# Kernel optimization log

Measured on AMD Instinct MI355X. Metric: run time of the kernel, lower is better.

## Reference

```python
"""One inference step (1 layer) of a hybrid decoder: parallel branches [A: LongNet-style
dilated sliding-window attention (3 head groups), B: chunked causal gMLP spatial gating]
merged by per-channel sigmoid gates, then a squared-ReLU MLP, all with sandwich RMSNorm.
NoPE.

Inputs:
  x_prompt       (BATCH, SEQ, D_MODEL)        positions 0..SEQ-1
  x_sample       (DEC_BATCH, DEC_SEQ, D_MODEL) positions PAST_LEN..PAST_LEN+DEC_SEQ-1
  cache_kv_w128  (DEPTH, DEC_BATCH, min(128, PAST_LEN), 2, 4, 64)   window buffer, [k, v]
  cache_kv_w512  (DEPTH, DEC_BATCH, min(512, PAST_LEN), 2, 4, 64)
  cache_kv_w2048 (DEPTH, DEC_BATCH, min(2048, PAST_LEN), 2, 4, 64)
  weights with a leading DEPTH axis.
Returns the tuple
  (y_prompt        (BATCH, SEQ, D_MODEL),
   y_sample        (DEC_BATCH, DEC_SEQ, D_MODEL),
   kv_w128_prompt  (DEPTH, BATCH, min(128, SEQ), 2, 4, 64),
   kv_w512_prompt  (DEPTH, BATCH, min(512, SEQ), 2, 4, 64),
   kv_w2048_prompt (DEPTH, BATCH, min(2048, SEQ), 2, 4, 64),
   kv_w128_sample  (DEPTH, DEC_BATCH, DEC_SEQ, 2, 4, 64),   new rows to append to the buffer
   kv_w512_sample  (DEPTH, DEC_BATCH, DEC_SEQ, 2, 4, 64),
   kv_w2048_sample (DEPTH, DEC_BATCH, DEC_SEQ, 2, 4, 64),
   sg_v_sample     (DEPTH, DEC_BATCH, DEC_SEQ, 512))        normalised gMLP gate rows of the open chunk
"""
import jax
import jax.numpy as jnp
from jax import lax


D_MODEL = 1024
BATCH = 8
SEQ = 2048
DEPTH = 1
DEC_BATCH = 128
DEC_SEQ = 4
PAST_LEN = 2048

HEAD_DIM = 64
HEADS_PER_GROUP = 4
DIL_GROUPS = ((128, 1), (512, 4), (2048, 16))
N_DGROUPS = len(DIL_GROUPS)
ATTN_WIDTH = N_DGROUPS * HEADS_PER_GROUP * HEAD_DIM
COMB_WIDTH = HEADS_PER_GROUP * HEAD_DIM
BLOCK = 128
CHUNK = 128
SG_GROUPS = 4
SG_WIDTH = 512
SG_GROUP_DIM = SG_WIDTH // SG_GROUPS
D_FF = 4 * D_MODEL
IN_WIDTH = 3 * ATTN_WIDTH + 2 * SG_WIDTH + 2 * D_MODEL
EPS = 1e-6
NEG = -1e30
SCALE = HEAD_DIM ** -0.5


def rms_norm(x, g):
    xf = x.astype(jnp.float32)
    y = xf * lax.rsqrt(jnp.mean(xf * xf, axis=-1, keepdims=True) + EPS)
    return (y * g.astype(jnp.float32)).astype(x.dtype)


def layer_norm(x, g, b):
    xf = x.astype(jnp.float32)
    mu = jnp.mean(xf, axis=-1, keepdims=True)
    var = jnp.mean(jnp.square(xf - mu), axis=-1, keepdims=True)
    y = (xf - mu) * lax.rsqrt(var + EPS)
    return (y * g.astype(jnp.float32) + b.astype(jnp.float32)).astype(x.dtype)


def project_inputs(h, w_in, b_gate):
    p = h @ w_in
    a = ATTN_WIDTH
    zs = 3 * a
    gs = zs + 2 * SG_WIDTH
    heads = h.shape[:-1] + (N_DGROUPS, HEADS_PER_GROUP, HEAD_DIM)
    q = p[..., :a].reshape(heads)
    k = p[..., a:2 * a].reshape(heads)
    v = p[..., 2 * a:zs].reshape(heads)
    z = jax.nn.gelu(p[..., zs:gs], approximate=False)
    gates = jax.nn.sigmoid((p[..., gs:] + b_gate).astype(jnp.float32)).astype(h.dtype)
    return q, k, v, z[..., :SG_WIDTH], z[..., SG_WIDTH:], gates[..., :D_MODEL], gates[..., D_MODEL:]


def banded_attention(q, k, v, reach):
    n, L, H, hd = q.shape
    nb = -(-L // BLOCK)
    lp = nb * BLOCK
    qb = jnp.pad(q, ((0, 0), (0, lp - L), (0, 0), (0, 0))).reshape(n, nb, BLOCK, H, hd)

    def key_blocks(t):
        tp = jnp.pad(t, ((0, 0), (BLOCK, lp - L), (0, 0), (0, 0))).reshape(n, nb + 1, BLOCK, H, hd)
        return jnp.concatenate([tp[:, :-1], tp[:, 1:]], axis=2)

    kb, vb = key_blocks(k), key_blocks(v)
    s = jnp.einsum('nbqhd,nbkhd->nbhqk', qb, kb).astype(jnp.float32) * SCALE
    qi = jnp.arange(BLOCK)[:, None]
    ki = jnp.arange(2 * BLOCK)[None, :]
    dist = qi + BLOCK - ki
    kpos = (jnp.arange(nb)[:, None, None] - 1) * BLOCK + ki[None]
    mask = (dist >= 0) & (dist <= reach) & (kpos >= 0)
    s = jnp.where(mask[None, :, None], s, NEG)
    lse = jax.nn.logsumexp(s, axis=-1)
    p = jnp.exp(s - lse[..., None]).astype(v.dtype)
    o = jnp.einsum('nbhqk,nbkhd->nbqhd', p, vb).reshape(n, lp, H, hd)[:, :L]
    lse = lse.transpose(0, 1, 3, 2).reshape(n, lp, H)[:, :L]
    return o, lse


def dilated_group_prompt(q, k, v, window, dil):
    b, s, H, hd = q.shape
    L = s // dil

    def to_res(t):
        return t.reshape(b, L, dil, H, hd).transpose(0, 2, 1, 3, 4).reshape(b * dil, L, H, hd)

    o, lse = banded_attention(to_res(q), to_res(k), to_res(v), window // dil)
    o = o.reshape(b, dil, L, H, hd).transpose(0, 2, 1, 3, 4).reshape(b, s, H, hd)
    lse = lse.reshape(b, dil, L, H).transpose(0, 2, 1, 3).reshape(b, s, H)
    return o, lse


def dilated_group_sample(q, k, v, buf, window, dil):
    t = q.shape[1]
    wb = buf.shape[1]
    kc = jnp.concatenate([buf[:, :, 0], k], axis=1)
    vc = jnp.concatenate([buf[:, :, 1], v], axis=1)
    n_keys = window // dil + 1
    idx = wb + jnp.arange(t)[:, None] - dil * jnp.arange(n_keys)[None, :]
    valid = idx >= 0
    idx = jnp.maximum(idx, 0)
    kg = kc[:, idx]
    vg = vc[:, idx]
    s = jnp.einsum('bthd,btjhd->bhtj', q, kg).astype(jnp.float32) * SCALE
    s = jnp.where(valid[None, None], s, NEG)
    lse = jax.nn.logsumexp(s, axis=-1)
    p = jnp.exp(s - lse[..., None]).astype(v.dtype)
    o = jnp.einsum('bhtj,btjhd->bthd', p, vg)
    return o, lse.transpose(0, 2, 1)


def merge_dilations(outs, lses):
    alpha = jax.nn.softmax(jnp.stack(lses, 0), axis=0).astype(outs[0].dtype)
    o = jnp.einsum('gbsh,gbshd->bshd', alpha, jnp.stack(outs, 0))
    return o.reshape(o.shape[:2] + (COMB_WIDTH,))


def spatial_gate_prompt(z1, z2, ln_z_g, ln_z_b, w_spatial, b_spatial):
    b, s, _ = z1.shape
    zn = layer_norm(z2, ln_z_g, ln_z_b).reshape(b, s // CHUNK, CHUNK, SG_GROUPS, SG_GROUP_DIM)
    mix = jnp.einsum('gts,bcsgk->bctgk', jnp.tril(w_spatial), zn) + b_spatial.T[:, :, None]
    return z1 * mix.reshape(b, s, SG_WIDTH)


def spatial_gate_sample(z1, z2, ln_z_g, ln_z_b, w_spatial, b_spatial):
    b, t, _ = z1.shape
    zn = layer_norm(z2, ln_z_g, ln_z_b)
    zg = zn.reshape(b, t, SG_GROUPS, SG_GROUP_DIM)
    mix = jnp.einsum('gts,bsgk->btgk', jnp.tril(w_spatial)[:, :t, :t], zg) + b_spatial[:, :t].T[:, :, None]
    return z1 * mix.reshape(b, t, SG_WIDTH), zn


def run_layer(x, bufs, norm_pre_mix, w_in, b_gate, ln_z_g, ln_z_b, w_spatial, b_spatial,
              w_ao, w_bo, w_out, norm_post_mix, norm_pre_ffn, w_up, w_down, norm_post_ffn):
    h = rms_norm(x, norm_pre_mix)
    q, k, v, z1, z2, g_a, g_b = project_inputs(h, w_in, b_gate)
    outs, lses, kv_new = [], [], []
    for gi, (win, dil) in enumerate(DIL_GROUPS):
        qg, kg, vg = q[:, :, gi], k[:, :, gi], v[:, :, gi]
        if bufs is None:
            o, lse = dilated_group_prompt(qg, kg, vg, win, dil)
            keep = min(win, x.shape[1])
            kv_new.append(jnp.stack([kg[:, -keep:], vg[:, -keep:]], axis=2))
        else:
            o, lse = dilated_group_sample(qg, kg, vg, bufs[gi], win, dil)
            kv_new.append(jnp.stack([kg, vg], axis=2))
        outs.append(o)
        lses.append(lse)
    o_a = merge_dilations(outs, lses)
    if bufs is None:
        o_b = spatial_gate_prompt(z1, z2, ln_z_g, ln_z_b, w_spatial, b_spatial)
        sg_new = None
    else:
        o_b, sg_new = spatial_gate_sample(z1, z2, ln_z_g, ln_z_b, w_spatial, b_spatial)
    merged = g_a * (o_a @ w_ao) + g_b * (o_b @ w_bo)
    x = x + rms_norm(merged @ w_out, norm_post_mix)
    h2 = rms_norm(x, norm_pre_ffn)
    f = jnp.square(jax.nn.relu(h2 @ w_up)) @ w_down
    x = x + rms_norm(f, norm_post_ffn)
    return x, kv_new, sg_new


def setup_inputs(seed: int = 0) -> dict:
    key = jax.random.key(seed)
    ks = jax.random.split(key, 24)
    f32 = jnp.float32

    def nrm(k, shape, scale):
        return jax.random.normal(k, shape, f32) * scale

    def gain(k, n):
        return 1.0 + 0.05 * jax.random.normal(k, (DEPTH, n), f32)

    def cache(k, win):
        return nrm(k, (DEPTH, DEC_BATCH, min(win, PAST_LEN), 2, HEADS_PER_GROUP, HEAD_DIM), 1.0)

    return {
        'x_prompt': nrm(ks[0], (BATCH, SEQ, D_MODEL), 1.0),
        'x_sample': nrm(ks[1], (DEC_BATCH, DEC_SEQ, D_MODEL), 1.0),
        'cache_kv_w128': cache(ks[2], DIL_GROUPS[0][0]),
        'cache_kv_w512': cache(ks[3], DIL_GROUPS[1][0]),
        'cache_kv_w2048': cache(ks[4], DIL_GROUPS[2][0]),
        'norm_pre_mix': gain(ks[5], D_MODEL),
        'w_in': nrm(ks[6], (DEPTH, D_MODEL, IN_WIDTH), D_MODEL ** -0.5),
        'b_gate': nrm(ks[7], (DEPTH, 2 * D_MODEL), 0.02),
        'ln_z_g': gain(ks[8], SG_WIDTH),
        'ln_z_b': nrm(ks[9], (DEPTH, SG_WIDTH), 0.02),
        'w_spatial': nrm(ks[10], (DEPTH, SG_GROUPS, CHUNK, CHUNK), CHUNK ** -0.5),
        'b_spatial': 1.0 + nrm(ks[11], (DEPTH, SG_GROUPS, CHUNK), 0.1),
        'w_ao': nrm(ks[12], (DEPTH, COMB_WIDTH, D_MODEL), COMB_WIDTH ** -0.5),
        'w_bo': nrm(ks[13], (DEPTH, SG_WIDTH, D_MODEL), SG_WIDTH ** -0.5),
        'w_out': nrm(ks[14], (DEPTH, D_MODEL, D_MODEL), D_MODEL ** -0.5),
        'norm_post_mix': gain(ks[15], D_MODEL),
        'norm_pre_ffn': gain(ks[16], D_MODEL),
        'w_up': nrm(ks[17], (DEPTH, D_MODEL, D_FF), D_MODEL ** -0.5),
        'w_down': nrm(ks[18], (DEPTH, D_FF, D_MODEL), D_FF ** -0.5),
        'norm_post_ffn': gain(ks[19], D_MODEL),
    }


def reference(x_prompt, x_sample, cache_kv_w128, cache_kv_w512, cache_kv_w2048,
              norm_pre_mix, w_in, b_gate, ln_z_g, ln_z_b, w_spatial, b_spatial,
              w_ao, w_bo, w_out, norm_post_mix, norm_pre_ffn, w_up, w_down, norm_post_ffn):
    y_p, y_s = x_prompt, x_sample
    kv_p = [[] for _ in DIL_GROUPS]
    kv_s = [[] for _ in DIL_GROUPS]
    sg_s = []
    for l in range(DEPTH):
        weights = (norm_pre_mix[l], w_in[l], b_gate[l], ln_z_g[l], ln_z_b[l], w_spatial[l],
                   b_spatial[l], w_ao[l], w_bo[l], w_out[l], norm_post_mix[l], norm_pre_ffn[l],
                   w_up[l], w_down[l], norm_post_ffn[l])
        y_p, kvp, _ = run_layer(y_p, None, *weights)
        bufs = (cache_kv_w128[l], cache_kv_w512[l], cache_kv_w2048[l])
        y_s, kvs, sgn = run_layer(y_s, bufs, *weights)
        for gi in range(N_DGROUPS):
            kv_p[gi].append(kvp[gi])
            kv_s[gi].append(kvs[gi])
        sg_s.append(sgn)
    return (y_p, y_s,
            jnp.stack(kv_p[0]), jnp.stack(kv_p[1]), jnp.stack(kv_p[2]),
            jnp.stack(kv_s[0]), jnp.stack(kv_s[1]), jnp.stack(kv_s[2]),
            jnp.stack(sg_s))
```

## Files before the change

### kernel.hip

```cpp
#include <hip/hip_runtime.h>
#include <hip/hip_cooperative_groups.h>
#include <cstdio>
#include <cstdint>
namespace cg = cooperative_groups;
namespace pg8 {
#define PG8_LAS __attribute__((address_space(3)))
typedef unsigned short bf16_t;
typedef short bf16x8 __attribute__((ext_vector_type(8)));
typedef float f32x4 __attribute__((ext_vector_type(4)));
typedef unsigned u32x4 __attribute__((ext_vector_type(4)));
constexpr int BM = 256, BK = 64, HALF = 128, HTB = HALF * BK * 2  , STAGE_BYTES = 8 * HTB, NXCD = 8, WGM = 8;

__host__ __device__ __forceinline__ int lds_byte(int r, int c) { const int st = (r >> 4) * 2 + (c >> 5), rr = r & 15, cc = c & 31, ob = rr * 64 + cc * 2; return st * 1024 + (ob ^ (((ob >> 9) & 1) << 5)); }
__host__ __device__ __forceinline__ void stage_rc(int b, int& R, int& C) { const int st = b / 1024, sb = b % 1024, swz = sb ^ (((sb >> 9) & 1) << 5); R = (st >> 1) * 16 + swz / 64; C = (st & 1) * 32 + (swz % 64) / 2; }
__host__ __device__ __forceinline__ int perm32(int rho) { const int n = rho >> 4, i = rho & 15; return 8 * (i >> 2) + 4 * n + (i & 3); }

struct Unit { int pm, pn; };
struct Gemm { const bf16_t* A; const bf16_t* Bt; int M, N, K; };

struct StaticOrder {
    int nM, nN, nwg, G, c;
    __host__ __device__ void init(int M, int N, int G_, int c_) { nM = M / BM; nN = N / BM; nwg = nM * nN; G = G_; c = c_; }
    __host__ __device__ bool next(int i, Unit& u) const {
        const long L = (long)i * G + c; if (L >= nwg) return false;
        int wgid = (int)L; { const int q = nwg / NXCD, r = nwg % NXCD, xcd = wgid % NXCD, off = wgid / NXCD; wgid = (xcd < r ? xcd * (q + 1) : r * (q + 1) + (xcd - r) * q) + off; }
        const int nig = WGM * nN, gid = wgid / nig, fm = gid * WGM, gsz = (nM - fm) < WGM ? (nM - fm) : WGM;
        u.pm = fm + ((wgid % nig) % gsz); u.pn = (wgid % nig) / gsz; return true;
    }
    __device__ __forceinline__ void a_ready(const Unit&) const {}
    __device__ __forceinline__ void done(const Unit&) const {}
};
__device__ __forceinline__ unsigned cvt_pk_bf16(float lo, float hi) { unsigned r; asm volatile("v_cvt_pk_bf16_f32 %0, %1, %2" : "=v"(r) : "v"(lo), "v"(hi)); return r; }
typedef float f32x2 __attribute__((ext_vector_type(2)));
template <class Epi, class Sched, bool ALIGN_EPI = false, bool SP2 = false>
__device__ __forceinline__ void gemm_phase(PG8_LAS unsigned char* lds, const Gemm g, const Sched& S, const Epi& E) {
    int tid_ = threadIdx.x; asm volatile("" : "+v"(tid_));
    const int tid = tid_, wid = __builtin_amdgcn_readfirstlane(tid >> 6), lane = tid & 63, wr = wid >> 2, wc = wid & 3, fr = lane & 15, fq = lane >> 4;
    const int K = g.K, nt = K / BK;
    unsigned voffA[2], voffB[2];
#pragma unroll
    for (int i = 0; i < 2; ++i) { int R, C; stage_rc(tid * 16 + i * 8192, R, C); const int Rb = Epi::PERM ? ((R & ~31) + perm32(R & 31)) : R;
        voffA[i] = (unsigned)(R * K + C) * 2u; voffB[i] = (unsigned)(Rb * K + C) * 2u; }
    const size_t kstep = (size_t)(BK * 2);
    const size_t hstep = (size_t)HALF * K * 2;
    const size_t tstep = 2 * hstep;
    const unsigned ldsw = (unsigned)wid * 1024u;
    const int aoff = lds_byte(wr * 64 + fr, fq * 8), boff = lds_byte(wc * 32 + fr, fq * 8);
#define PG8_SA(b, h) (((b) * 2 + (h)) * HTB)
#define PG8_SB(b, h) ((4 + (b) * 2 + (h)) * HTB)
#define PG8_STAGE(bufoff, gbase, voff) do { _Pragma("unroll") for (int _i = 0; _i < 2; ++_i) \
        __builtin_amdgcn_global_load_lds((const unsigned*)((const char*)(gbase) + (voff)[_i]), (PG8_LAS unsigned*)(lds + (bufoff) + ldsw + _i * 8192), 16, 0, 0); } while (0)
#define PG8_LDA(dst, b, h) do { _Pragma("unroll") for (int m = 0; m < 4; ++m) _Pragma("unroll") for (int k = 0; k < 2; ++k) dst[m][k] = *(const PG8_LAS bf16x8*)(lds + PG8_SA(b, h) + aoff + m * 2048 + k * 1024); } while (0)
#define PG8_LDB(dst, b, h) do { _Pragma("unroll") for (int n = 0; n < 2; ++n) _Pragma("unroll") for (int k = 0; k < 2; ++k) dst[n][k] = *(const PG8_LAS bf16x8*)(lds + PG8_SB(b, h) + boff + n * 2048 + k * 1024); } while (0)
#define PG8_MMA(ai, bj, At, Bt) do { __builtin_amdgcn_s_setprio(1); _Pragma("unroll") for (int m = 0; m < 4; ++m) _Pragma("unroll") for (int n = 0; n < 2; ++n) _Pragma("unroll") for (int k = 0; k < 2; ++k) \
        acc[ai][bj][m][n] = __builtin_amdgcn_mfma_f32_16x16x32_bf16(Bt[n][k], At[m][k], acc[ai][bj][m][n], 0, 0, 0); __builtin_amdgcn_s_setprio(0); } while (0)
#define PG8_WAIT_V(n) asm volatile("s_waitcnt vmcnt(" #n ")" ::: "memory")
#define PG8_WAIT_L(n) asm volatile("s_waitcnt lgkmcnt(" #n ")" ::: "memory")
#define PG8_BAR __builtin_amdgcn_s_barrier()
#define PG8_SCHED __builtin_amdgcn_sched_barrier(0)
    Unit cur, nxt; int ui = 0;
    if (!S.next(0, cur)) return;
    f32x4 acc[2][2][4][2];
#pragma unroll
    for (int a = 0; a < 2; ++a)
#pragma unroll
        for (int b = 0; b < 2; ++b)
#pragma unroll
            for (int m = 0; m < 4; ++m)
#pragma unroll
                for (int n = 0; n < 2; ++n) acc[a][b][m][n] = (f32x4){0.f, 0.f, 0.f, 0.f};
    bf16x8 At[4][2], B0[2][2], B1[2][2];
    const char* cA = (const char*)g.A + (size_t)cur.pm * tstep; const char* cB = (const char*)g.Bt + (size_t)cur.pn * tstep;
    S.a_ready(cur);
    if constexpr (SP2) {
        PG8_STAGE(PG8_SB(0, 0), cB, voffB); PG8_STAGE(PG8_SB(0, 1), cB + hstep, voffB); PG8_STAGE(PG8_SA(0, 0), cA, voffA); PG8_STAGE(PG8_SA(0, 1), cA + hstep, voffA);
        if (wr == 1) PG8_BAR;
        PG8_WAIT_V(2); PG8_BAR;
        PG8_STAGE(PG8_SB(1, 0), cB + kstep, voffB); PG8_STAGE(PG8_SA(1, 0), cA + kstep, voffA); PG8_STAGE(PG8_SB(1, 1), cB + hstep + kstep, voffB);
        PG8_WAIT_V(6); PG8_BAR;
    } else {
        PG8_STAGE(PG8_SB(0, 0), cB, voffB); PG8_STAGE(PG8_SA(0, 0), cA, voffA); PG8_STAGE(PG8_SB(0, 1), cB + hstep, voffB); PG8_STAGE(PG8_SA(0, 1), cA + hstep, voffA);
        if (wr == 1) PG8_BAR;
        PG8_WAIT_V(4); PG8_BAR;
        PG8_STAGE(PG8_SB(1, 0), cB + kstep, voffB); PG8_STAGE(PG8_SA(1, 0), cA + kstep, voffA); PG8_STAGE(PG8_SB(1, 1), cB + hstep + kstep, voffB);
        PG8_WAIT_V(6); PG8_BAR;
    }
    for (;;) {
        const bool has_next = S.next(ui + 1, nxt);
        const char* nA = has_next ? (const char*)g.A + (size_t)nxt.pm * tstep : cA; const char* nB = has_next ? (const char*)g.Bt + (size_t)nxt.pn * tstep : cB;
        for (int t = 0; t < nt; t += 2) {
            const bool last = (t == nt - 2);
            const char* a1 = cA + (size_t)(t + 1) * kstep;
            const char* a2 = last ? nA : cA + (size_t)(t + 2) * kstep; const char* b2 = last ? nB : cB + (size_t)(t + 2) * kstep;
            const char* a3 = a2 + kstep; const char* b3 = b2 + kstep;
            if (last && has_next) S.a_ready(nxt);
            if constexpr (SP2) {
            PG8_LDB(B0, 0, 0); PG8_LDB(B1, 0, 1); PG8_SCHED; PG8_LDA(At, 0, 0); PG8_STAGE(PG8_SA(1, 1), a1 + hstep, voffA);
            PG8_WAIT_V(8); PG8_WAIT_L(0); PG8_BAR; PG8_MMA(0, 0, At, B0); PG8_MMA(0, 1, At, B1); PG8_BAR; PG8_SCHED;
            PG8_LDA(At, 0, 1); PG8_STAGE(PG8_SB(0, 0), b2, voffB); PG8_STAGE(PG8_SB(0, 1), b2 + hstep, voffB); PG8_STAGE(PG8_SA(0, 0), a2, voffA);
            PG8_WAIT_V(8); PG8_WAIT_L(0); PG8_BAR; PG8_MMA(1, 0, At, B0); PG8_MMA(1, 1, At, B1); PG8_BAR; PG8_SCHED;
            PG8_LDB(B0, 1, 0); PG8_LDB(B1, 1, 1); PG8_SCHED; PG8_LDA(At, 1, 0); PG8_STAGE(PG8_SA(0, 1), a2 + hstep, voffA);
            PG8_WAIT_V(8); PG8_WAIT_L(0); PG8_BAR; PG8_MMA(0, 0, At, B0); PG8_MMA(0, 1, At, B1); PG8_BAR; PG8_SCHED;
            PG8_LDA(At, 1, 1); PG8_STAGE(PG8_SB(1, 0), b3, voffB); PG8_STAGE(PG8_SB(1, 1), b3 + hstep, voffB); PG8_STAGE(PG8_SA(1, 0), a3, voffA);
            PG8_WAIT_V(8); PG8_WAIT_L(0); PG8_BAR; PG8_MMA(1, 0, At, B0); PG8_MMA(1, 1, At, B1); PG8_BAR; PG8_SCHED;
            } else {
            PG8_LDB(B0, 0, 0); PG8_SCHED; PG8_LDA(At, 0, 0); PG8_STAGE(PG8_SA(1, 1), a1 + hstep, voffA);
            PG8_WAIT_L(8); PG8_BAR; PG8_WAIT_L(0); PG8_MMA(0, 0, At, B0); PG8_BAR; PG8_SCHED;
            PG8_LDB(B1, 0, 1); PG8_STAGE(PG8_SB(0, 0), b2, voffB);
            PG8_BAR; PG8_WAIT_L(0); PG8_MMA(0, 1, At, B1); PG8_BAR;
            PG8_LDA(At, 0, 1); PG8_STAGE(PG8_SA(0, 0), a2, voffA);
            PG8_BAR; PG8_WAIT_L(0); PG8_MMA(1, 0, At, B0); PG8_BAR; PG8_SCHED;
            PG8_STAGE(PG8_SB(0, 1), b2 + hstep, voffB);
            PG8_WAIT_V(6); PG8_BAR; PG8_MMA(1, 1, At, B1); PG8_BAR;
            PG8_LDB(B0, 1, 0); PG8_SCHED; PG8_LDA(At, 1, 0); PG8_STAGE(PG8_SA(0, 1), a2 + hstep, voffA);
            PG8_WAIT_L(8); PG8_BAR; PG8_WAIT_L(0); PG8_MMA(0, 0, At, B0); PG8_BAR; PG8_SCHED;
            PG8_LDB(B1, 1, 1); PG8_STAGE(PG8_SB(1, 0), b3, voffB);
            PG8_BAR; PG8_WAIT_L(0); PG8_MMA(0, 1, At, B1); PG8_BAR;
            PG8_LDA(At, 1, 1); PG8_STAGE(PG8_SA(1, 0), a3, voffA);
            PG8_BAR; PG8_WAIT_L(0); PG8_MMA(1, 0, At, B0); PG8_BAR; PG8_SCHED;
            PG8_STAGE(PG8_SB(1, 1), b3 + hstep, voffB);
            PG8_WAIT_V(6); PG8_BAR; PG8_MMA(1, 1, At, B1); PG8_BAR;
            }
        }
        if constexpr (ALIGN_EPI) { if (wr == 0) PG8_BAR; }
        if constexpr (!Epi::AFTER_DRAIN) { E(acc, cur, wr, wc, fr, fq); S.done(cur); }
        if (!has_next) break;
#pragma unroll
        for (int a = 0; a < 2; ++a)
#pragma unroll
            for (int b = 0; b < 2; ++b)
#pragma unroll
                for (int m = 0; m < 4; ++m)
#pragma unroll
                    for (int n = 0; n < 2; ++n) acc[a][b][m][n] = (f32x4){0.f, 0.f, 0.f, 0.f};
        cur = nxt; cA = nA; cB = nB; ++ui;
        if constexpr (ALIGN_EPI) { if (wr == 1) PG8_BAR; }
    }
    PG8_WAIT_V(0);
    if constexpr (!ALIGN_EPI) { if (wr == 0) PG8_BAR; }
    PG8_BAR;
    if constexpr (Epi::AFTER_DRAIN) { E.fused(acc, cur, wr, wc, fr, fq, lds, wid, lane); S.done(cur); }
#undef PG8_SA
#undef PG8_SB
#undef PG8_STAGE
#undef PG8_LDA
#undef PG8_LDB
#undef PG8_MMA
#undef PG8_WAIT_V
#undef PG8_WAIT_L
#undef PG8_BAR
#undef PG8_SCHED
}
}

using pg8::bf16_t; using pg8::bf16x8; using pg8::f32x4; using pg8::u32x4; using pg8::Unit; using pg8::cvt_pk_bf16;
#define LAS __attribute__((address_space(3)))
typedef unsigned long long u64;
typedef unsigned u32x2 __attribute__((ext_vector_type(2)));

constexpr int MP = 16384, MS = 512, MT = MP + MS;
constexpr int DM = 1024, NIN = 5376, FF = 4096, NQKV = 2304;
constexpr float EPS = 1e-6f, SCALE = 0.125f, LOG2E = 1.4426950408889634f;
constexpr size_t O_Y = 0, O_KVP0 = 17301504, O_KVP1 = 17825792, O_KVP2 = 19922944, O_KVS0 = 28311552, O_KVS1 = 28573696, O_KVS2 = 28835840, O_SG = 29097984;
constexpr size_t al(size_t x) { return (x + 4095) & ~(size_t)4095; }
constexpr size_t WS_RSS   = 0;
constexpr size_t WS_WIN   = al(WS_RSS + 2 * MT * 4);
constexpr size_t WS_WAO   = al(WS_WIN + (size_t)NIN * DM * 2);
constexpr size_t WS_WBO   = al(WS_WAO + (size_t)DM * 256 * 2);
constexpr size_t WS_WOUT  = al(WS_WBO + (size_t)DM * 512 * 2);
constexpr size_t WS_WUP   = al(WS_WOUT + (size_t)DM * DM * 2);
constexpr size_t WS_WDN   = al(WS_WUP + (size_t)FF * DM * 2);
constexpr size_t WS_XN    = al(WS_WDN + (size_t)DM * FF * 2);
constexpr size_t WS_QKV   = al(WS_XN + (size_t)MT * DM * 2);
constexpr size_t WS_VT    = al(WS_QKV + (size_t)MT * NQKV * 2);
constexpr size_t WS_Z     = al(WS_VT + (size_t)8 * 3 * 4 * 64 * 2048 * 2);
constexpr size_t WS_G     = al(WS_Z + (size_t)MT * 1024 * 2);
constexpr size_t WS_OA    = al(WS_G + (size_t)MT * 2048 * 2);
constexpr size_t WS_OB    = al(WS_OA + (size_t)MT * 256 * 2);
constexpr size_t WS_T     = al(WS_OB + (size_t)MT * 512 * 2);
constexpr size_t WS_MG    = al(WS_T + (size_t)MT * DM * 4);
constexpr size_t WS_U     = al(WS_MG + (size_t)MT * DM * 2);
constexpr size_t WS_END   = al(WS_U + (size_t)MT * FF * 2);
constexpr int LDS_BYTES = 147456;

__device__ __forceinline__ float bf2f(unsigned short h) { return __builtin_bit_cast(float, (unsigned)h << 16); }
__device__ __forceinline__ float bflo(unsigned w) { return __builtin_bit_cast(float, w << 16); }
__device__ __forceinline__ float bfhi(unsigned w) { return __builtin_bit_cast(float, w & 0xffff0000u); }
__device__ __forceinline__ unsigned f2bf(float f) { unsigned u = __builtin_bit_cast(unsigned, f); return (u + 0x7fffu + ((u >> 16) & 1u)) >> 16; }
__device__ __forceinline__ unsigned pk2(float lo, float hi) { return f2bf(lo) | (f2bf(hi) << 16); }
__device__ __forceinline__ float wave_sum(float v) {
#pragma unroll
    for (int o = 1; o < 64; o <<= 1) v += __shfl_xor(v, o);
    return v;
}
__device__ __forceinline__ f32x4 mfma16(bf16x8 a, bf16x8 b, f32x4 c) { return __builtin_amdgcn_mfma_f32_16x16x32_bf16(a, b, c, 0, 0, 0); }

#define EPI_LOOP for (int ai = 0; ai < 2; ++ai) _Pragma("unroll") for (int m = 0; m < 4; ++m) _Pragma("unroll") for (int bj = 0; bj < 2; ++bj)

struct EpiIn {
    static constexpr bool PERM = true, AFTER_DRAIN = false;
    bf16_t* QKV; bf16_t* VT; bf16_t* Z; bf16_t* G; float* out; const float* bgate;
    __device__ __forceinline__ void operator()(const f32x4 (&acc)[2][2][4][2], const Unit& u, int wr, int wc, int fr, int fq) const {
        const int pn = u.pn, row0 = u.pm * 256 + wr * 64 + fr, cl0 = wc * 32 + 8 * fq;
        if (pn < 9) {
            const int g = pn % 3, kvsel = (pn >= 6) ? 1 : 0, sh = 2 * g;
#pragma unroll
            EPI_LOOP {
                const int row = row0 + ai * 128 + m * 16, cl = cl0 + bj * 128;
                const f32x4 v0 = acc[ai][bj][m][0], v1 = acc[ai][bj][m][1];
                u32x4 w; w.x = cvt_pk_bf16(v0[0], v0[1]); w.y = cvt_pk_bf16(v0[2], v0[3]); w.z = cvt_pk_bf16(v1[0], v1[1]); w.w = cvt_pk_bf16(v1[2], v1[3]);
                *(u32x4*)(QKV + (size_t)row * NQKV + pn * 256 + cl) = w;
                if (pn >= 3) {
                    float* dst = nullptr;
                    if (row < MP) {
                        const int b = row >> 11, s = row & 2047;
                        if (g == 0) { if (s >= 1920) dst = out + O_KVP0 + ((size_t)(b * 128 + s - 1920) * 2 + kvsel) * 256; }
                        else if (g == 1) { if (s >= 1536) dst = out + O_KVP1 + ((size_t)(b * 512 + s - 1536) * 2 + kvsel) * 256; }
                        else dst = out + O_KVP2 + ((size_t)(b * 2048 + s) * 2 + kvsel) * 256;
                        if (pn >= 6) {
                            const int r = s & ((1 << sh) - 1), mm = s >> sh, L = 2048 >> sh;
                            bf16_t* vt = VT + ((size_t)((b * 3 + g) * 256 + cl)) * 2048 + r * L + mm;
                            vt[0 * 2048] = (bf16_t)(w.x & 0xffff); vt[1 * 2048] = (bf16_t)(w.x >> 16); vt[2 * 2048] = (bf16_t)(w.y & 0xffff); vt[3 * 2048] = (bf16_t)(w.y >> 16);
                            vt[4 * 2048] = (bf16_t)(w.z & 0xffff); vt[5 * 2048] = (bf16_t)(w.z >> 16); vt[6 * 2048] = (bf16_t)(w.w & 0xffff); vt[7 * 2048] = (bf16_t)(w.w >> 16);
                        }
                    } else {
                        const int rs = row - MP;
                        dst = out + (g == 0 ? O_KVS0 : (g == 1 ? O_KVS1 : O_KVS2)) + ((size_t)rs * 2 + kvsel) * 256;
                    }
                    if (dst) { *(f32x4*)(dst + cl) = v0; *(f32x4*)(dst + cl + 4) = v1; }
                }
            }
        } else if (pn < 13) {
#pragma unroll
            EPI_LOOP {
                const int row = row0 + ai * 128 + m * 16, cl = cl0 + bj * 128;
                f32x4 v0 = acc[ai][bj][m][0], v1 = acc[ai][bj][m][1];
#pragma unroll
                for (int e = 0; e < 4; ++e) { v0[e] = 0.5f * v0[e] * (1.f + erff(v0[e] * 0.70710678118654752f)); v1[e] = 0.5f * v1[e] * (1.f + erff(v1[e] * 0.70710678118654752f)); }
                u32x4 w; w.x = cvt_pk_bf16(v0[0], v0[1]); w.y = cvt_pk_bf16(v0[2], v0[3]); w.z = cvt_pk_bf16(v1[0], v1[1]); w.w = cvt_pk_bf16(v1[2], v1[3]);
                *(u32x4*)(Z + (size_t)row * 1024 + (pn - 9) * 256 + cl) = w;
            }
        } else {
#pragma unroll
            EPI_LOOP {
                const int row = row0 + ai * 128 + m * 16, cg_ = (pn - 13) * 256 + cl0 + bj * 128;
                const f32x4 b0 = *(const f32x4*)(bgate + cg_), b1 = *(const f32x4*)(bgate + cg_ + 4);
                f32x4 v0 = acc[ai][bj][m][0] + b0, v1 = acc[ai][bj][m][1] + b1;
#pragma unroll
                for (int e = 0; e < 4; ++e) { v0[e] = 1.f / (1.f + __expf(-v0[e])); v1[e] = 1.f / (1.f + __expf(-v1[e])); }
                u32x4 w; w.x = cvt_pk_bf16(v0[0], v0[1]); w.y = cvt_pk_bf16(v0[2], v0[3]); w.z = cvt_pk_bf16(v1[0], v1[1]); w.w = cvt_pk_bf16(v1[2], v1[3]);
                *(u32x4*)(G + (size_t)row * 2048 + cg_) = w;
            }
        }
    }
};

struct EpiGateA {
    static constexpr bool PERM = true, AFTER_DRAIN = false;
    const bf16_t* G; float* T;
    __device__ __forceinline__ void operator()(const f32x4 (&acc)[2][2][4][2], const Unit& u, int wr, int wc, int fr, int fq) const {
        const int row0 = u.pm * 256 + wr * 64 + fr, c0 = u.pn * 256 + wc * 32 + 8 * fq;
#pragma unroll
        EPI_LOOP {
            const int row = row0 + ai * 128 + m * 16, col = c0 + bj * 128;
            const u32x4 gw = *(const u32x4*)(G + (size_t)row * 2048 + col);
            f32x4 v0 = acc[ai][bj][m][0], v1 = acc[ai][bj][m][1];
            v0[0] *= bflo(gw.x); v0[1] *= bfhi(gw.x); v0[2] *= bflo(gw.y); v0[3] *= bfhi(gw.y);
            v1[0] *= bflo(gw.z); v1[1] *= bfhi(gw.z); v1[2] *= bflo(gw.w); v1[3] *= bfhi(gw.w);
            float* t = T + (size_t)row * DM + col;
            *(f32x4*)t = v0; *(f32x4*)(t + 4) = v1;
        }
    }
};
struct EpiGateB {
    static constexpr bool PERM = true, AFTER_DRAIN = false;
    const bf16_t* G; const float* T; bf16_t* MG;
    __device__ __forceinline__ void operator()(const f32x4 (&acc)[2][2][4][2], const Unit& u, int wr, int wc, int fr, int fq) const {
        const int row0 = u.pm * 256 + wr * 64 + fr, c0 = u.pn * 256 + wc * 32 + 8 * fq;
#pragma unroll
        EPI_LOOP {
            const int row = row0 + ai * 128 + m * 16, col = c0 + bj * 128;
            const u32x4 gw = *(const u32x4*)(G + (size_t)row * 2048 + 1024 + col);
            const float* t = T + (size_t)row * DM + col;
            f32x4 v0 = *(const f32x4*)t, v1 = *(const f32x4*)(t + 4);
            const f32x4 a0 = acc[ai][bj][m][0], a1 = acc[ai][bj][m][1];
            v0[0] += a0[0] * bflo(gw.x); v0[1] += a0[1] * bfhi(gw.x); v0[2] += a0[2] * bflo(gw.y); v0[3] += a0[3] * bfhi(gw.y);
            v1[0] += a1[0] * bflo(gw.z); v1[1] += a1[1] * bfhi(gw.z); v1[2] += a1[2] * bflo(gw.w); v1[3] += a1[3] * bfhi(gw.w);
            u32x4 w; w.x = cvt_pk_bf16(v0[0], v0[1]); w.y = cvt_pk_bf16(v0[2], v0[3]); w.z = cvt_pk_bf16(v1[0], v1[1]); w.w = cvt_pk_bf16(v1[2], v1[3]);
            *(u32x4*)(MG + (size_t)row * DM + col) = w;
        }
    }
};
struct EpiSS {
    static constexpr bool PERM = true, AFTER_DRAIN = false;
    float* T; float* rss;
    __device__ __forceinline__ void operator()(const f32x4 (&acc)[2][2][4][2], const Unit& u, int wr, int wc, int fr, int fq) const {
        const int row0 = u.pm * 256 + wr * 64 + fr, c0 = u.pn * 256 + wc * 32 + 8 * fq;
#pragma unroll
        for (int ai = 0; ai < 2; ++ai)
#pragma unroll
            for (int m = 0; m < 4; ++m) {
                const int row = row0 + ai * 128 + m * 16; float s = 0.f;
#pragma unroll
                for (int bj = 0; bj < 2; ++bj) {
                    const f32x4 v0 = acc[ai][bj][m][0], v1 = acc[ai][bj][m][1];
                    float* t = T + (size_t)row * DM + c0 + bj * 128;
                    *(f32x4*)t = v0; *(f32x4*)(t + 4) = v1;
                    s += (v0[0] * v0[0] + v0[1] * v0[1]) + (v0[2] * v0[2] + v0[3] * v0[3]) + (v1[0] * v1[0] + v1[1] * v1[1]) + (v1[2] * v1[2] + v1[3] * v1[3]);
                }
                s += __shfl_xor(s, 16); s += __shfl_xor(s, 32);
                if (fq == 0) atomicAdd(rss + row, s);
            }
    }
};
struct EpiUp {
    static constexpr bool PERM = true, AFTER_DRAIN = false;
    bf16_t* U;
    __device__ __forceinline__ void operator()(const f32x4 (&acc)[2][2][4][2], const Unit& u, int wr, int wc, int fr, int fq) const {
// ... 166 lines not shown
__device__ __forceinline__ void sgate_prompt_unit(int u, const bf16_t* Z, const float* lng, const float* lnb, const float* Wsp, const float* bsp, bf16_t* OB, LAS unsigned char* lds, int wave, int lane) {
    const int chunk = u >> 2, gg = u & 3;
    for (int i = 0; i < 16; ++i) {
        const int tok = wave * 16 + i; const size_t row = (size_t)chunk * 128 + tok;
        const u32x4 raw = *(const u32x4*)(Z + row * 1024 + 512 + 8 * lane);
        float x[8] = {bflo(raw.x), bfhi(raw.x), bflo(raw.y), bfhi(raw.y), bflo(raw.z), bfhi(raw.z), bflo(raw.w), bfhi(raw.w)};
        float s = 0.f;
#pragma unroll
        for (int e = 0; e < 8; ++e) s += x[e];
        const float mean = wave_sum(s) * (1.f / 512.f); float s2 = 0.f;
#pragma unroll
        for (int e = 0; e < 8; ++e) { x[e] -= mean; s2 += x[e] * x[e]; }
        const float rstd = rsqrtf(wave_sum(s2) * (1.f / 512.f) + EPS);
        if ((lane >> 4) == gg) {
            const int fl = 8 * (lane & 15);
#pragma unroll
            for (int e = 0; e < 8; ++e) { const float zn = x[e] * rstd * lng[8 * lane + e] + lnb[8 * lane + e]; *(LAS bf16_t*)(lds + (fl + e) * ZT_ROW + tok * 2) = (bf16_t)f2bf(zn); }
        }
    }
    __syncthreads();
    const int q = lane & 15, c = lane >> 4, t = wave * 16 + q;
    f32x4 acc[8];
#pragma unroll
    for (int kt = 0; kt < 8; ++kt) acc[kt] = (f32x4){0.f, 0.f, 0.f, 0.f};
    const int nks = (wave >> 1) + 1;
    for (int ks = 0; ks < nks; ++ks) {
        const float* wp = Wsp + ((size_t)gg * 128 + t) * 128 + 32 * ks + 8 * c;
        f32x4 w0 = *(const f32x4*)wp, w1 = *(const f32x4*)(wp + 4);
        const int sb = 32 * ks + 8 * c;
#pragma unroll
        for (int e = 0; e < 4; ++e) { if (sb + e > t) w0[e] = 0.f; if (sb + 4 + e > t) w1[e] = 0.f; }
        u32x4 aw; aw.x = cvt_pk_bf16(w0[0], w0[1]); aw.y = cvt_pk_bf16(w0[2], w0[3]); aw.z = cvt_pk_bf16(w1[0], w1[1]); aw.w = cvt_pk_bf16(w1[2], w1[3]);
        const bf16x8 af = __builtin_bit_cast(bf16x8, aw);
#pragma unroll
        for (int kt = 0; kt < 8; ++kt) {
            const bf16x8 bfr = *(const LAS bf16x8*)(lds + (16 * kt + q) * ZT_ROW + sb * 2);
            acc[kt] = mfma16(af, bfr, acc[kt]);
        }
    }
#pragma unroll
    for (int i = 0; i < 4; ++i) {
        const int tt = wave * 16 + 4 * c + i; const size_t row = (size_t)chunk * 128 + tt; const float bb = bsp[gg * 128 + tt];
#pragma unroll
        for (int kt = 0; kt < 8; ++kt) {
            const int col = gg * 128 + 16 * kt + q;
            const float z1 = bf2f(Z[row * 1024 + col]);
            OB[row * 512 + col] = (bf16_t)f2bf(z1 * (acc[kt][i] + bb));
        }
    }
    __syncthreads();
}

__device__ __forceinline__ void attn_sample_item(int it, const KArgs& a, const bf16_t* QKV, bf16_t* OA, LAS unsigned char* lds, int wave, int lane) {
    const int db = it >> 2, t = it & 3;
    LAS float* pm = (LAS float*)lds;
    LAS float* pl = pm + 32;
    LAS float* pacc = pm + 64;
    if (wave < 6) {
        const int g = wave % 3, half = wave / 3, sh = 2 * g, wb = 128 << sh;
        const float* cache = (g == 0 ? a.in[2] : (g == 1 ? a.in[3] : a.in[4])) + (size_t)db * wb * 512;
        const int hh = lane >> 4, dd = 4 * (lane & 15);
        const size_t rowq = (size_t)(MP + db * 4 + t) * NQKV;
        const u32x2 qw = *(const u32x2*)(QKV + rowq + g * 256 + hh * 64 + dd);
        const float q0 = bflo(qw.x), q1 = bfhi(qw.x), q2 = bflo(qw.y), q3 = bfhi(qw.y);
        float m = -1e30f, l = 0.f, a0 = 0.f, a1 = 0.f, a2 = 0.f, a3 = 0.f;
        const int jn = t >> sh;
        int jlo = jn + 1, jhi = 65;
        if (half == 0) {
            for (int j = 0; j <= jn; ++j) {
                const size_t rk = (size_t)(MP + db * 4 + t - (j << sh)) * NQKV + g * 256 + hh * 64 + dd;
                const u32x2 kw = *(const u32x2*)(QKV + rk + 768), vw = *(const u32x2*)(QKV + rk + 1536);
                float d = q0 * bflo(kw.x) + q1 * bfhi(kw.x) + q2 * bflo(kw.y) + q3 * bfhi(kw.y);
                d += __shfl_xor(d, 1); d += __shfl_xor(d, 2); d += __shfl_xor(d, 4); d += __shfl_xor(d, 8);
                const float sc = d * SCALE, mn = fmaxf(m, sc), cr = __expf(m - mn), p = __expf(sc - mn);
                l = l * cr + p; a0 = a0 * cr + p * bflo(vw.x); a1 = a1 * cr + p * bfhi(vw.x); a2 = a2 * cr + p * bflo(vw.y); a3 = a3 * cr + p * bfhi(vw.y); m = mn;
            }
        } else { jlo = 65; jhi = 129; }
        for (int j0 = jlo; j0 < jhi; j0 += 8) {
            f32x4 kk[8], vv[8];
#pragma unroll
            for (int e = 0; e < 8; ++e) {
                const int j = min(j0 + e, jhi - 1);
                const float* p = cache + (size_t)(wb + t - (j << sh)) * 512 + hh * 64 + dd;
                kk[e] = *(const f32x4*)p; vv[e] = *(const f32x4*)(p + 256);
            }
#pragma unroll
            for (int e = 0; e < 8; ++e) {
                float d = q0 * kk[e][0] + q1 * kk[e][1] + q2 * kk[e][2] + q3 * kk[e][3];
                d += __shfl_xor(d, 1); d += __shfl_xor(d, 2); d += __shfl_xor(d, 4); d += __shfl_xor(d, 8);
                const float sc = (j0 + e < jhi) ? d * SCALE : -1e30f;
                const float mn = fmaxf(m, sc), cr = __expf(m - mn), p = __expf(sc - mn);
                l = l * cr + p; a0 = a0 * cr + p * vv[e][0]; a1 = a1 * cr + p * vv[e][1]; a2 = a2 * cr + p * vv[e][2]; a3 = a3 * cr + p * vv[e][3]; m = mn;
            }
        }
        if ((lane & 15) == 0) { pm[wave * 4 + hh] = m; pl[wave * 4 + hh] = l; }
        *(LAS f32x4*)(pacc + wave * 256 + hh * 64 + dd) = (f32x4){a0, a1, a2, a3};
    }
    __syncthreads();
    {
        const int tid = wave * 64 + lane;
        if (tid < 256) {
            const int hh = tid >> 6;
            float mm = -1e30f;
#pragma unroll
            for (int w = 0; w < 6; ++w) mm = fmaxf(mm, pm[w * 4 + hh]);
            float ll = 0.f, o = 0.f;
#pragma unroll
            for (int w = 0; w < 6; ++w) { const float e = __expf(pm[w * 4 + hh] - mm); ll += pl[w * 4 + hh] * e; o += pacc[w * 256 + tid] * e; }
            OA[(size_t)(MP + db * 4 + t) * 256 + tid] = (bf16_t)f2bf(o / ll);
        }
    }
    __syncthreads();
}

__device__ __forceinline__ void sgate_sample_item(int db, const KArgs& a, const bf16_t* Z, bf16_t* OB, int lane) {
    const float* lng = a.in[8]; const float* lnb = a.in[9]; const float* Wsp = a.in[10]; const float* bsp = a.in[11];
    float zn[4][8];
    const int gg = lane >> 4;
#pragma unroll
    for (int t = 0; t < 4; ++t) {
        const size_t row = (size_t)MP + db * 4 + t;
        const u32x4 raw = *(const u32x4*)(Z + row * 1024 + 512 + 8 * lane);
        float x[8] = {bflo(raw.x), bfhi(raw.x), bflo(raw.y), bfhi(raw.y), bflo(raw.z), bfhi(raw.z), bflo(raw.w), bfhi(raw.w)};
        float s = 0.f;
#pragma unroll
        for (int e = 0; e < 8; ++e) s += x[e];
        const float mean = wave_sum(s) * (1.f / 512.f); float s2 = 0.f;
#pragma unroll
        for (int e = 0; e < 8; ++e) { x[e] -= mean; s2 += x[e] * x[e]; }
        const float rstd = rsqrtf(wave_sum(s2) * (1.f / 512.f) + EPS);
#pragma unroll
        for (int e = 0; e < 8; ++e) zn[t][e] = x[e] * rstd * lng[8 * lane + e] + lnb[8 * lane + e];
        float* so = a.out + O_SG + (size_t)(db * 4 + t) * 512 + 8 * lane;
        *(f32x4*)so = (f32x4){zn[t][0], zn[t][1], zn[t][2], zn[t][3]}; *(f32x4*)(so + 4) = (f32x4){zn[t][4], zn[t][5], zn[t][6], zn[t][7]};
    }
#pragma unroll
    for (int t = 0; t < 4; ++t) {
        const size_t row = (size_t)MP + db * 4 + t;
        const float bb = bsp[gg * 128 + t];
        float mix[8];
#pragma unroll
        for (int e = 0; e < 8; ++e) mix[e] = bb;
#pragma unroll
        for (int s = 0; s <= t; ++s) { const float w = Wsp[((size_t)gg * 128 + t) * 128 + s];
#pragma unroll
            for (int e = 0; e < 8; ++e) mix[e] += w * zn[s][e]; }
        const u32x4 zw = *(const u32x4*)(Z + row * 1024 + 8 * lane);
        u32x4 w; w.x = cvt_pk_bf16(bflo(zw.x) * mix[0], bfhi(zw.x) * mix[1]); w.y = cvt_pk_bf16(bflo(zw.y) * mix[2], bfhi(zw.y) * mix[3]);
        w.z = cvt_pk_bf16(bflo(zw.z) * mix[4], bfhi(zw.z) * mix[5]); w.w = cvt_pk_bf16(bflo(zw.w) * mix[6], bfhi(zw.w) * mix[7]);
        *(u32x4*)(OB + row * 512 + 8 * lane) = w;
    }
}

#ifndef PHM
#define PHM 0x1fff
#endif
__global__ void __launch_bounds__(512, 2) fwd_megakernel(KArgs a) {
    extern __shared__ __attribute__((aligned(16))) unsigned char lds_raw[];
    cg::grid_group grid = cg::this_grid();
    LAS unsigned char* lds = (LAS unsigned char*)lds_raw;
    const int G = gridDim.x, bid = blockIdx.x, NGW = G * 8;
#define FRESH_IDS int tid_ = threadIdx.x; asm volatile("" : "+v"(tid_)); const int lane = tid_ & 63, wave = __builtin_amdgcn_readfirstlane(tid_ >> 6), gw = bid * 8 + wave; (void)gw; (void)lane;
    unsigned char* ws = a.ws;
    bf16_t* XN = (bf16_t*)(ws + WS_XN); bf16_t* QKV = (bf16_t*)(ws + WS_QKV); bf16_t* VT = (bf16_t*)(ws + WS_VT); bf16_t* Zb = (bf16_t*)(ws + WS_Z);
    bf16_t* Gb = (bf16_t*)(ws + WS_G); bf16_t* OA = (bf16_t*)(ws + WS_OA); bf16_t* OB = (bf16_t*)(ws + WS_OB); float* T = (float*)(ws + WS_T);
    bf16_t* MG = (bf16_t*)(ws + WS_MG); bf16_t* U = (bf16_t*)(ws + WS_U); float* rss = (float*)(ws + WS_RSS);

    if (PHM & 1) { FRESH_IDS p0_prologue(a, lds, wave, lane, gw, NGW); }
    grid.sync();
    if (PHM & 2) {
        pg8::Gemm g{XN, (const bf16_t*)(ws + WS_WIN), MT, NIN, DM}; pg8::StaticOrder S; S.init(MT, NIN, G, bid);
        EpiIn E{QKV, VT, Zb, Gb, a.out, a.in[7]};
        pg8::gemm_phase<EpiIn, pg8::StaticOrder, true, true>(lds, g, S, E);
    }
    grid.sync();
    if (PHM & 4) { FRESH_IDS for (int u = bid; u < 256; u += G) attn_prompt_unit(u, QKV, VT, OA, lds, wave, lane); }
    if (PHM & 8) { FRESH_IDS for (int u = bid; u < 512; u += G) sgate_prompt_unit(u, Zb, a.in[8], a.in[9], a.in[10], a.in[11], OB, lds, wave, lane); }
    if (PHM & 16) { FRESH_IDS for (int it = bid; it < MS; it += G) attn_sample_item(it, a, QKV, OA, lds, wave, lane); }
    if (PHM & 32) { FRESH_IDS for (int db = gw; db < 128; db += NGW) sgate_sample_item(db, a, Zb, OB, lane); }
    grid.sync();
    if (PHM & 64) {
        pg8::Gemm g{OA, (const bf16_t*)(ws + WS_WAO), MT, DM, 256}; pg8::StaticOrder S; S.init(MT, DM, G, bid);
        EpiGateA E{Gb, T};
        pg8::gemm_phase<EpiGateA, pg8::StaticOrder, true, true>(lds, g, S, E);
    }
    if (PHM & 128) {
        pg8::Gemm g{OB, (const bf16_t*)(ws + WS_WBO), MT, DM, 512}; pg8::StaticOrder S; S.init(MT, DM, G, bid);
        EpiGateB E{Gb, T, MG};
        pg8::gemm_phase<EpiGateB, pg8::StaticOrder, true, true>(lds, g, S, E);
    }
    grid.sync();
    if (PHM & 256) {
        pg8::Gemm g{MG, (const bf16_t*)(ws + WS_WOUT), MT, DM, DM}; pg8::StaticOrder S; S.init(MT, DM, G, bid);
        EpiSS E{T, rss};
        pg8::gemm_phase<EpiSS, pg8::StaticOrder, true, true>(lds, g, S, E);
    }
    grid.sync();
    if (PHM & 512) {
        FRESH_IDS
        const float* g1 = a.in[15]; const float* g2 = a.in[16];
        for (int row = gw; row < MT; row += NGW) {
            const f32x4* xr = (const f32x4*)xrow_ptr(a, row) + lane; const f32x4* tr = (const f32x4*)(T + (size_t)row * DM) + lane;
            const float r1 = rsqrtf(rss[row] * (1.f / DM) + EPS);
            f32x4 v[4]; float s = 0.f;
#pragma unroll
            for (int j = 0; j < 4; ++j) { const f32x4 x = xr[64 * j], t = tr[64 * j], g = ((const f32x4*)g1)[lane + 64 * j];
                v[j] = x + t * r1 * g; s += (v[j][0] * v[j][0] + v[j][1] * v[j][1]) + (v[j][2] * v[j][2] + v[j][3] * v[j][3]); }
            const float r2 = rsqrtf(wave_sum(s) * (1.f / DM) + EPS);
            f32x4* yo = (f32x4*)(a.out + O_Y + (size_t)row * DM) + lane; u32x2* ho = (u32x2*)(XN + (size_t)row * DM) + lane;
#pragma unroll
            for (int j = 0; j < 4; ++j) { const f32x4 g = ((const f32x4*)g2)[lane + 64 * j]; yo[64 * j] = v[j];
                u32x2 w; w.x = pk2(v[j][0] * r2 * g[0], v[j][1] * r2 * g[1]); w.y = pk2(v[j][2] * r2 * g[2], v[j][3] * r2 * g[3]); ho[64 * j] = w; }
        }
    }
    grid.sync();
    if (PHM & 1024) {
        pg8::Gemm g{XN, (const bf16_t*)(ws + WS_WUP), MT, FF, DM}; pg8::StaticOrder S; S.init(MT, FF, G, bid);
        EpiUp E{U};
        pg8::gemm_phase<EpiUp, pg8::StaticOrder, true, true>(lds, g, S, E);
    }
    grid.sync();
    if (PHM & 2048) {
        pg8::Gemm g{U, (const bf16_t*)(ws + WS_WDN), MT, DM, FF}; pg8::StaticOrder S; S.init(MT, DM, G, bid);
        EpiSS E{T, rss + MT};
        pg8::gemm_phase<EpiSS, pg8::StaticOrder, true, true>(lds, g, S, E);
    }
    grid.sync();
    if (PHM & 4096) {
        FRESH_IDS
        const float* g3 = a.in[19];
        for (int row = gw; row < MT; row += NGW) {
            const f32x4* tr = (const f32x4*)(T + (size_t)row * DM) + lane; f32x4* yo = (f32x4*)(a.out + O_Y + (size_t)row * DM) + lane;
            const float r3 = rsqrtf(rss[MT + row] * (1.f / DM) + EPS);
#pragma unroll
            for (int j = 0; j < 4; ++j) { const f32x4 g = ((const f32x4*)g3)[lane + 64 * j]; yo[64 * j] = yo[64 * j] + tr[64 * j] * r3 * g; }
        }
    }
}

extern "C" void kernel_launch(void* const* d_in, const int* in_sizes, int n_in, void* d_out, int out_size, void* d_ws, size_t ws_size, hipStream_t stream) {
    static int grid_blocks = 0;
    if (grid_blocks == 0) {
        if (n_in != 20 || ws_size < WS_END) { fprintf(stderr, "kernel_launch: unexpected n_in %d / ws_size %zu (need %zu)\n", n_in, ws_size, (size_t)WS_END); grid_blocks = -1; return; }
        int dev = 0, cus = 0, per_cu = 0;
        (void)hipGetDevice(&dev);
        (void)hipDeviceGetAttribute(&cus, hipDeviceAttributeMultiprocessorCount, dev);
        (void)hipFuncSetAttribute((const void*)fwd_megakernel, hipFuncAttributeMaxDynamicSharedMemorySize, LDS_BYTES);
        (void)hipOccupancyMaxActiveBlocksPerMultiprocessor(&per_cu, (const void*)fwd_megakernel, 512, LDS_BYTES);
        if (per_cu < 1) { fprintf(stderr, "kernel_launch: occupancy query reports %d blocks per CU\n", per_cu); per_cu = 1; }
        if (per_cu > 1) per_cu = 1;
        grid_blocks = cus * per_cu;
    }
    if (grid_blocks < 0) return;
    KArgs a{};
    for (int i = 0; i < 20; ++i) a.in[i] = (const float*)d_in[i];
    a.out = (float*)d_out; a.ws = (unsigned char*)d_ws;
    void* kargs[] = {&a};
    hipError_t e = hipLaunchCooperativeKernel((const void*)fwd_megakernel, dim3(grid_blocks), dim3(512), kargs, LDS_BYTES, stream);
    if (e != hipSuccess) fprintf(stderr, "cooperative launch failed: %s (grid %d)\n", hipGetErrorString(e), grid_blocks);
}
```

Measured before the change: 1.262 ms.

## Replace cooperative grid.sync with hierarchical per-XCD atomic barrier

Swaps the cooperative-groups grid barriers between phases for a custom two-level barrier: blocks first arrive on a counter for their XCD, then one representative per XCD joins a top-level counter, with spin-sleep waits and a timeout escape. The workspace gains a barrier region that is zeroed by an extra memset before each launch. The aim is to cut grid-wide barrier latency and cross-die atomic contention. The cost is an extra memset call per launch and the risk of subtle memory-ordering or timeout bugs. The change also adds compile-time REP_* macros that repeat phases for profiling, all off by default.

```diff
diff --git a/kernel.hip b/kernel.hip
--- a/kernel.hip
+++ b/kernel.hip
@@ -163,7 +163,8 @@
 constexpr float EPS = 1e-6f, SCALE = 0.125f, LOG2E = 1.4426950408889634f;
 constexpr size_t O_Y = 0, O_KVP0 = 17301504, O_KVP1 = 17825792, O_KVP2 = 19922944, O_KVS0 = 28311552, O_KVS1 = 28573696, O_KVS2 = 28835840, O_SG = 29097984;
 constexpr size_t al(size_t x) { return (x + 4095) & ~(size_t)4095; }
-constexpr size_t WS_RSS   = 0;
+constexpr size_t WS_BAR   = 0;
+constexpr size_t WS_RSS   = 16384;
 constexpr size_t WS_WIN   = al(WS_RSS + 2 * MT * 4);
 constexpr size_t WS_WAO   = al(WS_WIN + (size_t)NIN * DM * 2);
 constexpr size_t WS_WBO   = al(WS_WAO + (size_t)DM * 256 * 2);
@@ -636,6 +637,82 @@
     }
 }
 
+#define XB_TMO      128
+#define XB_XCNT(j)  (256  + 64 * (j))
+#define XB_XSUB(j)  (1280 + 64 * (j))
+#define XB_XGEN(j)  (2304 + 64 * (j))
+#define XB_TOP      3328
+#define XB_TOPGEN   3392
+#define XCD_BAR_WORDS 3456
+#define XB_SPIN_CAP (1u << 18)
+
+__device__ __forceinline__ unsigned xb_ld(unsigned* p)              { return __hip_atomic_load(p, __ATOMIC_RELAXED, __HIP_MEMORY_SCOPE_AGENT); }
+__device__ __forceinline__ unsigned xb_add(unsigned* p, unsigned v) { return __hip_atomic_fetch_add(p, v, __ATOMIC_RELAXED, __HIP_MEMORY_SCOPE_AGENT); }
+__device__ __forceinline__ unsigned xb_xcc_id() { return (unsigned)__builtin_amdgcn_s_getreg((3 << 11) | 20) & 0xFu; }
+#define XB_SPIN(cond, bar) do { unsigned _sp = 0; while (cond) { __builtin_amdgcn_s_sleep(1); \
+    if ((++_sp & 255u) == 0u) { if (xb_ld(&(bar)[XB_TMO])) break; if (_sp > XB_SPIN_CAP) { atomicAdd(&(bar)[XB_TMO], 1u); break; } } } } while (0)
+
+struct XcdBarrier {
+    unsigned* bar; unsigned x;
+    volatile LAS unsigned* st;
+};
+
+__device__ __forceinline__ XcdBarrier xcd_barrier_post(unsigned* bar, volatile LAS unsigned* st) {
+    XcdBarrier b; b.bar = bar; b.x = xb_xcc_id(); b.st = st;
+    if (threadIdx.x == 0) (void)xb_add(&bar[XB_XCNT(b.x)], 1u);
+    return b;
+}
+__device__ __forceinline__ void xcd_barrier_complete(unsigned* bar, unsigned x, unsigned& nloc, unsigned& nx) {
+    const unsigned G = gridDim.x * gridDim.y * gridDim.z;
+    unsigned sum, cnt, mine, sp = 0u;
+    for (;;) {
+        sum = 0u; cnt = 0u; mine = 0u;
+#pragma unroll
+        for (unsigned j = 0; j < 16; ++j) { const unsigned c = xb_ld(&bar[XB_XCNT(j)]); sum += c; cnt += (c > 0u) ? 1u : 0u; mine = (j == x) ? c : mine; }
+        if (sum == G) break;
+        __builtin_amdgcn_s_sleep(1);
+        if ((++sp & 255u) == 0u) { if (xb_ld(&bar[XB_TMO])) break; if (sp > XB_SPIN_CAP) { atomicAdd(&bar[XB_TMO], 1u); break; } }
+    }
+    nloc = mine > 0u ? mine : 1u; nx = cnt > 0u ? cnt : 1u;
+}
+
+__device__ __forceinline__ void xcd_barrier(const XcdBarrier& b) {
+    asm volatile("s_waitcnt vmcnt(0)" ::: "memory");
+    __syncthreads();
+    if (threadIdx.x == 0) {
+        unsigned* bar = b.bar;
+        __builtin_amdgcn_s_waitcnt(0);
+        unsigned nloc = b.st[0], nx = b.st[1];
+        if (nloc == 0u) { xcd_barrier_complete(bar, b.x, nloc, nx); b.st[0] = nloc; b.st[1] = nx; }
+        const unsigned old = xb_add(&bar[XB_XSUB(b.x)], 1u);
+        const unsigned gen = old / nloc;
+        if (old + 1u == (gen + 1u) * nloc) {
+            __builtin_amdgcn_fence(__ATOMIC_RELEASE, "agent");
+            asm volatile("s_waitcnt vmcnt(0)" ::: "memory");
+            const unsigned og = xb_add(&bar[XB_TOP], 1u);
+            const unsigned tg = og / nx;
+            if (og + 1u == (tg + 1u) * nx) xb_add(&bar[XB_TOPGEN], 1u);
+            else XB_SPIN(xb_ld(&bar[XB_TOPGEN]) == tg, bar);
+            __builtin_amdgcn_fence(__ATOMIC_ACQUIRE, "agent");
+            xb_add(&bar[XB_XGEN(b.x)], 1u);
+            asm volatile("s_waitcnt vmcnt(0)" ::: "memory");
+        } else {
+            XB_SPIN(xb_ld(&bar[XB_XGEN(b.x)]) == gen, bar);
+            __builtin_amdgcn_fence(__ATOMIC_ACQUIRE, "agent");
+            asm volatile("s_waitcnt vmcnt(0)" ::: "memory");
+        }
+    }
+    __syncthreads();
+}
+
+#ifndef REP_A
+#define REP_A 1
+#define REP_B 1
+#define REP_C 1
+#define REP_P1 1
+#define REP_P5 1
+#define REP_SYNC 0
+#endif
 #ifndef PHM
 #define PHM 0x1fff
 #endif
@@ -646,6 +723,11 @@
     const int G = gridDim.x, bid = blockIdx.x, NGW = G * 8;
 #define FRESH_IDS int tid_ = threadIdx.x; asm volatile("" : "+v"(tid_)); const int lane = tid_ & 63, wave = __builtin_amdgcn_readfirstlane(tid_ >> 6), gw = bid * 8 + wave; (void)gw; (void)lane;
     unsigned char* ws = a.ws;
+    volatile LAS unsigned* bst = (volatile LAS unsigned*)(lds + 131072 + 64);
+    if (threadIdx.x < 2) bst[threadIdx.x] = 0u;
+    __syncthreads();
+    const XcdBarrier xbar = xcd_barrier_post((unsigned*)(ws + WS_BAR), bst);
+#define SEAM() xcd_barrier(xbar)
     bf16_t* XN = (bf16_t*)(ws + WS_XN); bf16_t* QKV = (bf16_t*)(ws + WS_QKV); bf16_t* VT = (bf16_t*)(ws + WS_VT); bf16_t* Zb = (bf16_t*)(ws + WS_Z);
     bf16_t* Gb = (bf16_t*)(ws + WS_G); bf16_t* OA = (bf16_t*)(ws + WS_OA); bf16_t* OB = (bf16_t*)(ws + WS_OB); float* T = (float*)(ws + WS_T);
     bf16_t* MG = (bf16_t*)(ws + WS_MG); bf16_t* U = (bf16_t*)(ws + WS_U); float* rss = (float*)(ws + WS_RSS);
@@ -656,13 +738,25 @@
         pg8::Gemm g{XN, (const bf16_t*)(ws + WS_WIN), MT, NIN, DM}; pg8::StaticOrder S; S.init(MT, NIN, G, bid);
         EpiIn E{QKV, VT, Zb, Gb, a.out, a.in[7]};
         pg8::gemm_phase<EpiIn, pg8::StaticOrder, true, true>(lds, g, S, E);
-    }
-    grid.sync();
+#if REP_P1 > 1
+        pg8::gemm_phase<EpiIn, pg8::StaticOrder, true, true>(lds, g, S, E);
+#endif
+    }
+    SEAM();
     if (PHM & 4) { FRESH_IDS for (int u = bid; u < 256; u += G) attn_prompt_unit(u, QKV, VT, OA, lds, wave, lane); }
+#if REP_A > 1
+    if (PHM & 4) { FRESH_IDS for (int u = bid; u < 256; u += G) attn_prompt_unit(u, QKV, VT, OA, lds, wave, lane); }
+#endif
     if (PHM & 8) { FRESH_IDS for (int u = bid; u < 512; u += G) sgate_prompt_unit(u, Zb, a.in[8], a.in[9], a.in[10], a.in[11], OB, lds, wave, lane); }
+#if REP_B > 1
+    if (PHM & 8) { FRESH_IDS for (int u = bid; u < 512; u += G) sgate_prompt_unit(u, Zb, a.in[8], a.in[9], a.in[10], a.in[11], OB, lds, wave, lane); }
+#endif
     if (PHM & 16) { FRESH_IDS for (int it = bid; it < MS; it += G) attn_sample_item(it, a, QKV, OA, lds, wave, lane); }
+#if REP_C > 1
+    if (PHM & 16) { FRESH_IDS for (int it = bid; it < MS; it += G) attn_sample_item(it, a, QKV, OA, lds, wave, lane); }
+#endif
     if (PHM & 32) { FRESH_IDS for (int db = gw; db < 128; db += NGW) sgate_sample_item(db, a, Zb, OB, lane); }
-    grid.sync();
+    SEAM();
     if (PHM & 64) {
         pg8::Gemm g{OA, (const bf16_t*)(ws + WS_WAO), MT, DM, 256}; pg8::StaticOrder S; S.init(MT, DM, G, bid);
         EpiGateA E{Gb, T};
@@ -673,13 +767,13 @@
         EpiGateB E{Gb, T, MG};
         pg8::gemm_phase<EpiGateB, pg8::StaticOrder, true, true>(lds, g, S, E);
     }
-    grid.sync();
+    SEAM();
     if (PHM & 256) {
         pg8::Gemm g{MG, (const bf16_t*)(ws + WS_WOUT), MT, DM, DM}; pg8::StaticOrder S; S.init(MT, DM, G, bid);
         EpiSS E{T, rss};
         pg8::gemm_phase<EpiSS, pg8::StaticOrder, true, true>(lds, g, S, E);
     }
-    grid.sync();
+    SEAM();
     if (PHM & 512) {
         FRESH_IDS
         const float* g1 = a.in[15]; const float* g2 = a.in[16];
@@ -697,19 +791,25 @@
                 u32x2 w; w.x = pk2(v[j][0] * r2 * g[0], v[j][1] * r2 * g[1]); w.y = pk2(v[j][2] * r2 * g[2], v[j][3] * r2 * g[3]); ho[64 * j] = w; }
         }
     }
-    grid.sync();
+    SEAM();
     if (PHM & 1024) {
         pg8::Gemm g{XN, (const bf16_t*)(ws + WS_WUP), MT, FF, DM}; pg8::StaticOrder S; S.init(MT, FF, G, bid);
         EpiUp E{U};
         pg8::gemm_phase<EpiUp, pg8::StaticOrder, true, true>(lds, g, S, E);
-    }
-    grid.sync();
+#if REP_P5 > 1
+        pg8::gemm_phase<EpiUp, pg8::StaticOrder, true, true>(lds, g, S, E);
+#endif
+    }
+    SEAM();
     if (PHM & 2048) {
         pg8::Gemm g{U, (const bf16_t*)(ws + WS_WDN), MT, DM, FF}; pg8::StaticOrder S; S.init(MT, DM, G, bid);
         EpiSS E{T, rss + MT};
         pg8::gemm_phase<EpiSS, pg8::StaticOrder, true, true>(lds, g, S, E);
     }
-    grid.sync();
+    SEAM();
+#if REP_SYNC > 0
+    for (int i = 0; i < REP_SYNC; ++i) grid.sync();
+#endif
     if (PHM & 4096) {
         FRESH_IDS
         const float* g3 = a.in[19];
@@ -736,6 +836,7 @@
         grid_blocks = cus * per_cu;
     }
     if (grid_blocks < 0) return;
+    if (hipMemsetAsync((char*)d_ws + WS_BAR, 0, 16384, stream) != hipSuccess) { fprintf(stderr, "kernel_launch: hipMemsetAsync failed\n"); return; }
     KArgs a{};
     for (int i = 0; i < 20; ++i) a.in[i] = (const float*)d_in[i];
     a.out = (float*)d_out; a.ws = (unsigned char*)d_ws;
```

Measured after the change: 1.095 ms. 13.2% less time.
